# Kernel optimization log

Hardware: AMD Instinct MI355X
Metric: run time of the kernel (lower is better)

## Reference

```python
import jax, jax.numpy as jnp
from jax import lax
import numpy as np

D_MODEL = 1024
BATCH = 32
SEQ = 2048
DEPTH = 1
DEC_BATCH = 16
DEC_SEQ = 16
PAST_LEN = 4096

CHUNK = 64
HEAD_DIM = 64
H_A = 8
H_B = 8
W_A = H_A * HEAD_DIM
W_B = H_B * HEAD_DIM
BAND_CHUNKS = 8
BAND_PAST = BAND_CHUNKS * CHUNK
BAND_LEN = BAND_PAST + CHUNK
MAX_REL = 128
Q_BLOCK = 128
PLE_DIM = 256
PEER_HEADS = 8
PEER_DK = 128
N_KEYS = 128
N_EXPERTS = N_KEYS * N_KEYS
PEER_TOPK = 16
PEER_TOKEN_BLOCK = 256
RMS_EPS = 1e-6
FORGET_BIAS_INIT = 3.0
IN_W = 3 * W_A + H_A + 3 * W_B + 2 * D_MODEL
IN_SPLITS = [int(s) for s in np.cumsum([W_A, W_A, W_A, H_A, W_B, W_B, W_B, D_MODEL])]


def rms_norm(x, g):
    xf = x.astype(jnp.float32)
    y = xf * lax.rsqrt(jnp.mean(xf * xf, axis=-1, keepdims=True) + RMS_EPS)
    return (y * g.astype(jnp.float32)).astype(x.dtype)


def mixer_projections(h, g_mix, w_in, b_f, qn_a, kn_a, qn_b, kn_b):
    B, T, _ = h.shape
    n1 = rms_norm(h, g_mix)
    z = n1 @ w_in
    qa, ka, va, fl, qb, kb, vb, ga, gb = jnp.split(z, IN_SPLITS, axis=-1)
    qa = rms_norm(qa.reshape(B, T, H_A, HEAD_DIM), qn_a)
    ka = rms_norm(ka.reshape(B, T, H_A, HEAD_DIM), kn_a)
    va = va.reshape(B, T, H_A, HEAD_DIM)
    qb = rms_norm(qb.reshape(B, T, H_B, HEAD_DIM), qn_b)
    kb = rms_norm(kb.reshape(B, T, H_B, HEAD_DIM), kn_b)
    vb = vb.reshape(B, T, H_B, HEAD_DIM)
    log_f = jax.nn.log_sigmoid(fl.astype(jnp.float32) + b_f.astype(jnp.float32))
    return qa, ka, va, log_f, qb, kb, vb, jax.nn.sigmoid(ga), jax.nn.sigmoid(gb)


def forgetting_attention_prompt(q, k, v, log_f):
    B, T, H, Dh = q.shape
    c = jnp.cumsum(log_f, axis=1)
    cT = c.transpose(0, 2, 1)
    nb = T // Q_BLOCK
    qb = q.reshape(B, nb, Q_BLOCK, H, Dh).transpose(1, 0, 2, 3, 4)
    cb = cT.reshape(B, H, nb, Q_BLOCK).transpose(2, 0, 1, 3)
    kpos = jnp.arange(T)
    scale = HEAD_DIM ** -0.5

    def block(args):
        i, qi, ci = args
        s = jnp.einsum('bqhd,bkhd->bhqk', qi, k).astype(jnp.float32) * scale
        s = s + ci[..., None] - cT[:, :, None, :]
        qpos = i * Q_BLOCK + jnp.arange(Q_BLOCK)
        s = jnp.where(kpos[None, :] <= qpos[:, None], s, -jnp.inf)
        p = jax.nn.softmax(s, axis=-1).astype(v.dtype)
        return jnp.einsum('bhqk,bkhd->bqhd', p, v)

    out = lax.map(block, (jnp.arange(nb), qb, cb))
    return out.transpose(1, 0, 2, 3, 4).reshape(B, T, H * Dh)


def forgetting_attention_sample(q, k_new, v_new, logf_new, k_cache, v_cache, logf_cache):
    B, n, H, Dh = q.shape
    P = k_cache.shape[1]
    k = jnp.concatenate([k_cache.astype(k_new.dtype), k_new], axis=1)
    v = jnp.concatenate([v_cache.astype(v_new.dtype), v_new], axis=1)
    c = jnp.cumsum(jnp.concatenate([logf_cache.astype(jnp.float32), logf_new], axis=1), axis=1)
    cT = c.transpose(0, 2, 1)
    s = jnp.einsum('bqhd,bkhd->bhqk', q, k).astype(jnp.float32) * (HEAD_DIM ** -0.5)
    s = s + cT[:, :, P:, None] - cT[:, :, None, :]
    mask = jnp.arange(P + n)[None, :] <= (P + jnp.arange(n))[:, None]
    s = jnp.where(mask, s, -jnp.inf)
    p = jax.nn.softmax(s, axis=-1).astype(v.dtype)
    return jnp.einsum('bhqk,bkhd->bqhd', p, v).reshape(B, n, H * Dh)


def rel_bias_lookup(rel_bias, rel):
    idx = jnp.clip(rel, -MAX_REL, MAX_REL) + MAX_REL
    return rel_bias[:, idx].astype(jnp.float32)


def chunk_band_prompt(q, k, v, rel_bias):
    B, T, H, Dh = q.shape
    nc = T // CHUNK
    kp = jnp.pad(k, ((0, 0), (BAND_PAST, 0), (0, 0), (0, 0)))
    vp = jnp.pad(v, ((0, 0), (BAND_PAST, 0), (0, 0), (0, 0)))
    qc = q.reshape(B, nc, CHUNK, H, Dh).transpose(1, 0, 2, 3, 4)
    i = jnp.arange(CHUNK)
    j = jnp.arange(BAND_LEN)
    bias = rel_bias_lookup(rel_bias, (j[None, :] - BAND_PAST) - i[:, None])
    scale = HEAD_DIM ** -0.5

    def chunk(args):
        c, qi = args
        kb = lax.dynamic_slice_in_dim(kp, c * CHUNK, BAND_LEN, axis=1)
        vb = lax.dynamic_slice_in_dim(vp, c * CHUNK, BAND_LEN, axis=1)
        s = jnp.einsum('bqhd,bkhd->bhqk', qi, kb).astype(jnp.float32) * scale + bias
        s = jnp.where(j >= BAND_PAST - c * CHUNK, s, -jnp.inf)
        p = jax.nn.softmax(s, axis=-1).astype(vb.dtype)
        return jnp.einsum('bhqk,bkhd->bqhd', p, vb)

    out = lax.map(chunk, (jnp.arange(nc), qc))
    return out.transpose(1, 0, 2, 3, 4).reshape(B, T, H * Dh)


def chunk_band_sample(q, k_new, v_new, k_cache, v_cache, rel_bias):
    B, n, H, Dh = q.shape
    L = k_cache.shape[1]
    k = jnp.concatenate([k_cache.astype(k_new.dtype), k_new], axis=1)
    v = jnp.concatenate([v_cache.astype(v_new.dtype), v_new], axis=1)
    i = jnp.arange(n)
    j = jnp.arange(L + n)
    bias = rel_bias_lookup(rel_bias, (j[None, :] - L) - i[:, None])
    s = jnp.einsum('bqhd,bkhd->bhqk', q, k).astype(jnp.float32) * (HEAD_DIM ** -0.5) + bias
    p = jax.nn.softmax(s, axis=-1).astype(v.dtype)
    return jnp.einsum('bhqk,bkhd->bqhd', p, v).reshape(B, n, H * Dh)


def peer_ffn(x, w_q, sub_keys, u, v):
    T, D = x.shape
    pad = (-T) % PEER_TOKEN_BLOCK
    xb = jnp.pad(x, ((0, pad), (0, 0))).reshape(-1, PEER_TOKEN_BLOCK, D)

    def block(xi):
        t = xi.shape[0]
        q = (xi @ w_q).reshape(t, PEER_HEADS, 2, PEER_DK // 2)
        s = jnp.einsum('thpc,hpnc->thpn', q, sub_keys).astype(jnp.float32)
        top_s, top_i = lax.top_k(s, PEER_TOPK)
        cand_s = (top_s[:, :, 0, :, None] + top_s[:, :, 1, None, :]).reshape(t, PEER_HEADS, PEER_TOPK * PEER_TOPK)
        cand_i = (top_i[:, :, 0, :, None] * N_KEYS + top_i[:, :, 1, None, :]).reshape(t, PEER_HEADS, PEER_TOPK * PEER_TOPK)
        best_s, pos = lax.top_k(cand_s, PEER_TOPK)
        idx = jnp.take_along_axis(cand_i, pos, axis=-1)
        g = jax.nn.softmax(best_s, axis=-1)
        hid = jax.nn.gelu(jnp.einsum('thkd,td->thk', u[idx], xi).astype(jnp.float32))
        wgt = (g * hid).astype(xi.dtype)
        return jnp.einsum('thk,thkd->td', wgt, v[idx])

    return lax.map(block, xb).reshape(-1, D)[:T]


def merge_and_channel(h, ya, yb, ga, gb, p_l, w_up_a, w_up_b, w_out, g_ffn, peer_wq, peer_subkeys,
                      peer_u, peer_v, g_ple, w_ple_gate, w_ple_proj):
    merged = ga * (ya @ w_up_a) + gb * (yb @ w_up_b)
    h = h + merged @ w_out
    B, T, D = h.shape
    n2 = rms_norm(h, g_ffn)
    h = h + peer_ffn(n2.reshape(B * T, D), peer_wq, peer_subkeys, peer_u, peer_v).reshape(B, T, D)
    gate = jax.nn.sigmoid(rms_norm(h, g_ple) @ w_ple_gate)
    return h + gate * (p_l @ w_ple_proj)


def setup_inputs(seed: int = 0) -> dict:
    key = jax.random.key(seed)
    ks = jax.random.split(key, 28)
    nrm = lambda k, shape, s=1.0: jax.random.normal(k, shape, jnp.float32) * s
    lb = min(BAND_PAST, PAST_LEN)
    return {
        "x_prompt": nrm(ks[0], (BATCH, SEQ, D_MODEL)),
        "x_sample": nrm(ks[1], (DEC_BATCH, DEC_SEQ, D_MODEL)),
        "cache_a_k": nrm(ks[2], (DEPTH, DEC_BATCH, PAST_LEN, H_A, HEAD_DIM)),
        "cache_a_v": nrm(ks[3], (DEPTH, DEC_BATCH, PAST_LEN, H_A, HEAD_DIM)),
        "cache_a_logf": jax.nn.log_sigmoid(nrm(ks[4], (DEPTH, DEC_BATCH, PAST_LEN, H_A)) + FORGET_BIAS_INIT),
        "cache_b_k": nrm(ks[5], (DEPTH, DEC_BATCH, lb, H_B, HEAD_DIM)),
        "cache_b_v": nrm(ks[6], (DEPTH, DEC_BATCH, lb, H_B, HEAD_DIM)),
        "p_prompt": nrm(ks[7], (DEPTH, BATCH, SEQ, PLE_DIM)),
        "p_sample": nrm(ks[8], (DEPTH, DEC_BATCH, DEC_SEQ, PLE_DIM)),
        "g_mix": 1.0 + nrm(ks[9], (DEPTH, D_MODEL), 0.02),
        "w_in": nrm(ks[10], (DEPTH, D_MODEL, IN_W), D_MODEL ** -0.5),
        "b_f": FORGET_BIAS_INIT + nrm(ks[11], (DEPTH, H_A), 0.1),
        "qn_a": 1.0 + nrm(ks[12], (DEPTH, HEAD_DIM), 0.02),
        "kn_a": 1.0 + nrm(ks[13], (DEPTH, HEAD_DIM), 0.02),
        "qn_b": 1.0 + nrm(ks[14], (DEPTH, HEAD_DIM), 0.02),
        "kn_b": 1.0 + nrm(ks[15], (DEPTH, HEAD_DIM), 0.02),
        "rel_bias_b": nrm(ks[16], (DEPTH, H_B, 2 * MAX_REL + 1), 0.1),
        "w_up_a": nrm(ks[17], (DEPTH, W_A, D_MODEL), W_A ** -0.5),
        "w_up_b": nrm(ks[18], (DEPTH, W_B, D_MODEL), W_B ** -0.5),
        "w_out": nrm(ks[19], (DEPTH, D_MODEL, D_MODEL), D_MODEL ** -0.5),
        "g_ffn": 1.0 + nrm(ks[20], (DEPTH, D_MODEL), 0.02),
        "peer_wq": nrm(ks[21], (DEPTH, D_MODEL, PEER_HEADS * PEER_DK), D_MODEL ** -0.5),
        "peer_subkeys": nrm(ks[22], (DEPTH, PEER_HEADS, 2, N_KEYS, PEER_DK // 2), (PEER_DK // 2) ** -0.5),
        "peer_u": nrm(ks[23], (DEPTH, N_EXPERTS, D_MODEL), D_MODEL ** -0.5),
        "peer_v": nrm(ks[24], (DEPTH, N_EXPERTS, D_MODEL), 0.25),
        "g_ple": 1.0 + nrm(ks[25], (DEPTH, D_MODEL), 0.02),
        "w_ple_gate": nrm(ks[26], (DEPTH, D_MODEL, D_MODEL), D_MODEL ** -0.5),
        "w_ple_proj": nrm(ks[27], (DEPTH, PLE_DIM, D_MODEL), PLE_DIM ** -0.5),
    }


def reference(x_prompt, x_sample, cache_a_k, cache_a_v, cache_a_logf, cache_b_k, cache_b_v, p_prompt, p_sample,
              g_mix, w_in, b_f, qn_a, kn_a, qn_b, kn_b, rel_bias_b, w_up_a, w_up_b, w_out, g_ffn,
              peer_wq, peer_subkeys, peer_u, peer_v, g_ple, w_ple_gate, w_ple_proj):
    hp, hs = x_prompt, x_sample
    akp, avp, afp, bkp, bvp = [], [], [], [], []
    aks, avs, afs, bks, bvs = [], [], [], [], []
    for l in range(DEPTH):
        proj = (g_mix[l], w_in[l], b_f[l], qn_a[l], kn_a[l], qn_b[l], kn_b[l])
        chan = (w_up_a[l], w_up_b[l], w_out[l], g_ffn[l], peer_wq[l], peer_subkeys[l], peer_u[l], peer_v[l],
                g_ple[l], w_ple_gate[l], w_ple_proj[l])
        qa, ka, va, lf, qb, kb, vb, ga, gb = mixer_projections(hp, *proj)
        ya = forgetting_attention_prompt(qa, ka, va, lf)
        yb = chunk_band_prompt(qb, kb, vb, rel_bias_b[l])
        hp = merge_and_channel(hp, ya, yb, ga, gb, p_prompt[l], *chan)
        akp.append(ka); avp.append(va); afp.append(lf)
        bkp.append(kb[:, -BAND_PAST:]); bvp.append(vb[:, -BAND_PAST:])
        qa, ka, va, lf, qb, kb, vb, ga, gb = mixer_projections(hs, *proj)
        ya = forgetting_attention_sample(qa, ka, va, lf, cache_a_k[l], cache_a_v[l], cache_a_logf[l])
        yb = chunk_band_sample(qb, kb, vb, cache_b_k[l], cache_b_v[l], rel_bias_b[l])
        hs = merge_and_channel(hs, ya, yb, ga, gb, p_sample[l], *chan)
        aks.append(ka); avs.append(va); afs.append(lf); bks.append(kb); bvs.append(vb)
    return (hp, hs,
            jnp.stack(akp), jnp.stack(avp), jnp.stack(afp), jnp.stack(bkp), jnp.stack(bvp),
# ... rest of the reference not shown
```

## Files before the change

### kernel.hip

```cpp
#include <hip/hip_runtime.h>
#include <hip/hip_cooperative_groups.h>
#include <cstdio>
namespace cg = cooperative_groups;

typedef unsigned short u16;
typedef unsigned int u32;
typedef short bf16x8 __attribute__((ext_vector_type(8)));
typedef short s16x4 __attribute__((ext_vector_type(4)));
typedef float f32x4 __attribute__((ext_vector_type(4)));
typedef unsigned int u32x4 __attribute__((ext_vector_type(4)));
typedef unsigned int u32x2 __attribute__((ext_vector_type(2)));
typedef __bf16 bf16x2_t __attribute__((ext_vector_type(2)));

#define DI __device__ __forceinline__
#define LAUNDER(x) asm volatile("" : "+v"(x))

constexpr int TP = 65536, TS = 256, TT = TP + TS;
constexpr float LOG2E = 1.4426950408889634f;
constexpr float EPS = 1e-6f;
constexpr float U_SCALE = 1024.f, V_SCALE = 128.f;

constexpr size_t O_AK_P = 67371008, O_AV_P = 100925440, O_AF_P = 134479872, O_BK_P = 135004160,
                 O_BV_P = 143392768, O_AK_S = 151781376, O_AV_S = 151912448, O_AF_S = 152043520,
                 O_BK_S = 152045568, O_BV_S = 152176640;
// ... 638 lines not shown
#pragma unroll
  for (int dt = 0; dt < 4; dt++)
#pragma unroll
    for (int j = 0; j < 4; j++) comb[(w * 16 + r) * 68 + dt * 16 + quad * 4 + j] = st.o[dt][j];
  if (quad == 0) {
    comb[(w * 16 + r) * 68 + 64] = st.m;
    comb[(w * 16 + r) * 68 + 65] = lt;
  }
  __syncthreads();
  if (w == 0) {
    float mw[4], M = -1e30f;
#pragma unroll
    for (int i = 0; i < 4; i++) { mw[i] = comb[(i * 16 + r) * 68 + 64]; M = fmaxf(M, mw[i]); }
    float Ls = 0.f, scl[4];
#pragma unroll
    for (int i = 0; i < 4; i++) { scl[i] = __builtin_amdgcn_exp2f(mw[i] - M); Ls += scl[i] * comb[(i * 16 + r) * 68 + 65]; }
    const float inv = 1.f / Ls;
#pragma unroll
    for (int dt = 0; dt < 4; dt++) {
      float ov[4];
#pragma unroll
      for (int j = 0; j < 4; j++) {
        float a = 0.f;
#pragma unroll
        for (int i = 0; i < 4; i++) a += scl[i] * comb[(i * 16 + r) * 68 + dt * 16 + quad * 4 + j];
        ov[j] = a * inv;
      }
      *(u32x2*)(Y + (tokbase + r) * 512 + h * 64 + dt * 16 + quad * 4) = (u32x2){pack2(ov[0], ov[1]), pack2(ov[2], ov[3])};
    }
  }
}

DI void phase2(const Params& P, char* smem) {
  constexpr int N_SA = 128, N_PA = 8192, N_PB = 8192, N_SB = 128;
  for (int it = blockIdx.x; it < N_SA + N_PA + N_PB + N_SB; it += gridDim.x) {
    int u = it;
    if (u < N_SA) { attn_sample_item<0>(P, smem, u >> 3, u & 7); continue; }
    u -= N_SA;
    if (u < N_PA) { int qt = 31 - (u >> 8), bh = u & 255; attn_prompt_item<0>(P, smem, bh >> 3, bh & 7, qt); continue; }
    u -= N_PA;
    if (u < N_PB) { int qt = 31 - (u >> 8), bh = u & 255; attn_prompt_item<1>(P, smem, bh >> 3, bh & 7, qt); continue; }
    u -= N_PB;
    attn_sample_item<1>(P, smem, u >> 3, u & 7);
  }
}

DI void phase3_tile(const Params& P, int mt, int nt, char* smem) {
  const int tid = threadIdx.x, lane = tid & 63, w = tid >> 6, wm = w >> 1, wn = w & 1, r = lane & 15, quad = lane >> 4;
  const int m0 = mt * 128, n0 = nt * 128;
  char* ws = P.ws;
  const u16* YA = (const u16*)(ws + W_XB);
  const u16* YB = YA + (size_t)TT * 512;
  const u16* GA = (const u16*)(ws + W_GA);
  const u16* GB = (const u16*)(ws + W_GB);
  u16* MRG = (u16*)(ws + W_QKV);
  f32x4 acc[4][4];
  zero_acc(acc);
  gemm_mainloop(YA + (size_t)m0 * 512, 512, (const u16*)(ws + W_WUPA) + (size_t)n0 * 512, 512, 512, (u16*)smem, acc);
  float* Cs = (float*)smem;
  const int c4 = tid & 31, rsub = tid >> 5;
  const size_t tofs = (size_t)m0 * 1024 + n0 + c4 * 4;
  stage_acc(acc, Cs);
#pragma unroll 4
  for (int p = 0; p < 16; p++) {
    const int row = p * 8 + rsub;
    const f32x4 v = *(const f32x4*)(Cs + row * CSTR + c4 * 4);
    const f32x4 gv = unpack4(*(const u32x2*)(GA + tofs + (size_t)row * 1024));
    *(u32x2*)(MRG + tofs + (size_t)row * 1024) = pack4(v * gv);
  }
  zero_acc(acc);
  gemm_mainloop(YB + (size_t)m0 * 512, 512, (const u16*)(ws + W_WUPB) + (size_t)n0 * 512, 512, 512, (u16*)smem, acc);
  stage_acc(acc, Cs);
#pragma unroll 4
  for (int p = 0; p < 16; p++) {
    const int row = p * 8 + rsub;
    const f32x4 v = *(const f32x4*)(Cs + row * CSTR + c4 * 4);
    const f32x4 gv = unpack4(*(const u32x2*)(GB + tofs + (size_t)row * 1024));
    const f32x4 m1 = unpack4(*(const u32x2*)(MRG + tofs + (size_t)row * 1024));
    *(u32x2*)(MRG + tofs + (size_t)row * 1024) = pack4(m1 + v * gv);
  }
}

DI void phase4_tile(const Params& P, int mt, int nt, char* smem) {
  const int tid = threadIdx.x, lane = tid & 63, w = tid >> 6, wm = w >> 1, wn = w & 1, r = lane & 15, quad = lane >> 4;
  const int m0 = mt * 128, n0 = nt * 128;
  char* ws = P.ws;
  const u16* MRG = (const u16*)(ws + W_QKV);
  u16* H1B = (u16*)(ws + W_QKV + SZ_ACT);
  float* SSQ2 = (float*)(ws + W_SSQ2);
  f32x4 acc[4][4];
  zero_acc(acc);
  gemm_mainloop(MRG + (size_t)m0 * 1024, 1024, (const u16*)(ws + W_WOUT) + (size_t)n0 * 1024, 1024, 1024, (u16*)smem, acc);
  const float* xb = m0 < TP ? P.x_p : P.x_s - (size_t)TP * 1024;
  float* Cs = (float*)smem;
  const int c4 = tid & 31, rsub = tid >> 5;
  const size_t tofs = (size_t)m0 * 1024 + n0 + c4 * 4;
  stage_acc(acc, Cs);
#pragma unroll 4
  for (int p = 0; p < 16; p++) {
    const int row = p * 8 + rsub;
    const f32x4 v = *(const f32x4*)(Cs + row * CSTR + c4 * 4);
    const f32x4 h1 = *(const f32x4*)(xb + tofs + (size_t)row * 1024) + v;
    *(f32x4*)(P.out + tofs + (size_t)row * 1024) = h1;
    *(u32x2*)(H1B + tofs + (size_t)row * 1024) = pack4(h1);
    float ss = h1.x * h1.x + h1.y * h1.y + h1.z * h1.z + h1.w * h1.w;
    ss += __shfl_xor(ss, 1);
    ss += __shfl_xor(ss, 2);
    ss += __shfl_xor(ss, 4);
    ss += __shfl_xor(ss, 8);
    ss += __shfl_xor(ss, 16);
    if (c4 == 0) SSQ2[(size_t)(m0 + row) * 16 + nt] = ss;
  }
}

DI void phase5_tile(const Params& P, int mt, int nt, char* smem) {
  const int tid = threadIdx.x, lane = tid & 63, w = tid >> 6, wm = w >> 1, wn = w & 1, r = lane & 15, quad = lane >> 4;
  const int m0 = mt * 128, n0 = nt * 128;
  char* ws = P.ws;
  const u16* H1B = (const u16*)(ws + W_QKV + SZ_ACT);
  u16* QP = (u16*)(ws + W_QKV + 2 * SZ_ACT);
  const float* SSQ2 = (const float*)(ws + W_SSQ2);
  float* rs_s = (float*)(smem + RS_OFF);
  __syncthreads();
  if (tid < 128) {
    float s = 0.f;
#pragma unroll
    for (int i = 0; i < 8; i++) s += SSQ2[(size_t)(m0 + tid) * 16 + i];
    rs_s[tid] = rsqrtf(s * (1.f / 1024.f) + EPS);
  }
  f32x4 acc[4][4];
  zero_acc(acc);
  gemm_mainloop(H1B + (size_t)m0 * 1024, 1024, (const u16*)(ws + W_WQ) + (size_t)n0 * 1024, 1024, 1024, (u16*)smem, acc);
  float* Cs = (float*)smem;
  const int c4 = tid & 31, rsub = tid >> 5;
  const size_t tofs = (size_t)m0 * 1024 + n0 + c4 * 4;
  stage_acc(acc, Cs);
#pragma unroll 4
  for (int p = 0; p < 16; p++) {
    const int row = p * 8 + rsub;
    const f32x4 v = *(const f32x4*)(Cs + row * CSTR + c4 * 4) * rs_s[row];
    *(u32x2*)(QP + tofs + (size_t)row * 1024) = pack4(v);
  }
}

DI void bitonic_merge16(u32 (&L)[16]) {
#pragma unroll
  for (int st = 8; st >= 1; st >>= 1)
#pragma unroll
    for (int i = 0; i < 16; i++)
      if ((i & st) == 0) { u32 hi = max(L[i], L[i + st]); u32 lo = min(L[i], L[i + st]); L[i] = hi; L[i + st] = lo; }
}
DI void phase6a_unit(const Params& P, int unit, char* smem) {
  const int tid = threadIdx.x, lane = tid & 63, w = tid >> 6, r = lane & 15, quad = lane >> 4;
  char* ws = P.ws;
  const u16* QP = (const u16*)(ws + W_QKV + 2 * SZ_ACT);
  const u16* SK = (const u16*)(ws + W_SK);
  u16* IDXo = (u16*)(ws + W_IDX);
  float* Go = (float*)(ws + W_G);
  float* sc = (float*)smem;
  u32* hl = (u32*)smem;
  u32* xl = (u32*)smem + 256 * 17;
  u32* lists = (u32*)(smem + 128 * 129 * 4);
  unsigned char* tabi = (unsigned char*)(smem + 128 * 129 * 4 + 128 * 17 * 4);
  unsigned char* tabj = tabi + 64;
  const int tok0 = unit * 64;
  __syncthreads();
  if (tid == 0) {
    int c = 0;
    for (int i = 0; i < 16; i++)
      for (int j = i + 1; j < 16; j++)
        if ((i + 1) * (j + 1) <= 16) { tabi[c] = (unsigned char)i; tabj[c] = (unsigned char)j; tabi[32 + c] = (unsigned char)j; tabj[32 + c] = (unsigned char)i; c++; }
    tabi[23] = 0; tabj[23] = 0; tabi[24] = 1; tabj[24] = 1;
    tabi[55] = 2; tabj[55] = 2; tabi[56] = 3; tabj[56] = 3;
  }
  for (int h = 0; h < 8; h++) {
#pragma unroll
    for (int p = 0; p < 2; p++) {
      const int hp = h * 2 + p;
      bf16x8 qf[2];
#pragma unroll
      for (int ks = 0; ks < 2; ks++)
        qf[ks] = *(const bf16x8*)(QP + (size_t)(tok0 + w * 16 + r) * 1024 + hp * 64 + ks * 32 + quad * 8);
#pragma unroll
      for (int nt = 0; nt < 8; nt++) {
        f32x4 a4 = (f32x4){0.f, 0.f, 0.f, 0.f};
#pragma unroll
        for (int ks = 0; ks < 2; ks++) {
          bf16x8 kf = *(const bf16x8*)(SK + (size_t)(hp * 128 + nt * 16 + r) * 64 + ks * 32 + quad * 8);
          a4 = mfma16(kf, qf[ks], a4);
        }
        float* d = sc + (p * 64 + w * 16 + r) * 129 + nt * 16 + quad * 4;
        d[0] = a4[0]; d[1] = a4[1]; d[2] = a4[2]; d[3] = a4[3];
      }
    }
    __syncthreads();
    u32 L[16];
    {
#pragma unroll
      for (int s = 0; s < 16; s++) L[s] = 0u;
      const int inst = tid & 127, half = tid >> 7;
      const float* row = sc + inst * 129 + half * 64;
#pragma unroll 4
      for (int i = 0; i < 64; i++) {
        u32 k = (mono(row[i]) & ~127u) | (u32)(half * 64 + i);
        insert16(L, k);
      }
    }
    __syncthreads();
#pragma unroll
    for (int s = 0; s < 16; s++) hl[tid * 17 + s] = L[s];
    __syncthreads();
    if (tid < 128) {
      u32 M[16];
#pragma unroll
      for (int s = 0; s < 16; s++) M[s] = max(L[s], hl[(tid + 128) * 17 + 15 - s]);
      bitonic_merge16(M);
#pragma unroll
      for (int s = 0; s < 16; s++) lists[tid * 17 + s] = M[s];
    }
    __syncthreads();
    if (tid < 128) {
      const int tok = tid & 63;
      const bool part = tid >= 64;
      float fa[16], fb[16];
#pragma unroll
      for (int s = 0; s < 16; s++) {
        const float va = unmono(lists[tok * 17 + s] & ~127u);
        const float vb = unmono(lists[(64 + tok) * 17 + s] & ~127u);
        fa[s] = part ? vb : va;
        fb[s] = part ? va : vb;
      }
      u32 L2[16];
#pragma unroll
      for (int s = 0; s < 16; s++) L2[s] = 0u;
      const u32 cbase = part ? 32u : 0u;
      {
        int c = 0;
#pragma unroll
        for (int i = 0; i < 16; i++)
#pragma unroll
          for (int j = i + 1; j < 16; j++)
            if ((i + 1) * (j + 1) <= 16) {
              insert16(L2, (mono(fa[i] + fb[j]) & ~63u) | (cbase + (u32)c));
              c++;
            }
      }
      insert16(L2, (mono(part ? fa[2] + fb[2] : fa[0] + fb[0]) & ~63u) | (cbase + 23u));
      insert16(L2, (mono(part ? fa[3] + fb[3] : fa[1] + fb[1]) & ~63u) | (cbase + 24u));
#pragma unroll
      for (int s = 0; s < 16; s++) xl[tid * 17 + s] = L2[s];
    }
    __syncthreads();
    if (tid < 64) {
      float val[16];
      u32 idx[16];
      float mx = -1e30f;
#pragma unroll
      for (int s = 0; s < 16; s++) {
        const u32 m = max(xl[tid * 17 + s], xl[(tid + 64) * 17 + 15 - s]);
        const u32 sl = m & 63u;
        const int i = tabi[sl], j = tabj[sl];
        const u32 au = lists[tid * 17 + i], bu = lists[(64 + tid) * 17 + j];
        val[s] = unmono(au & ~127u) + unmono(bu & ~127u);
        idx[s] = (au & 127u) * 128u + (bu & 127u);
        mx = fmaxf(mx, val[s]);
      }
      float sum = 0.f;
#pragma unroll
      for (int s = 0; s < 16; s++) { val[s] = __expf(val[s] - mx); sum += val[s]; }
      const float inv = 1.f / sum;
      const size_t so = ((size_t)(tok0 + tid) * 8 + h) * 16;
      {
        u32* ib = (u32*)(IDXo + (size_t)(tok0 + tid) * 128 + h * 2);
#pragma unroll
        for (int gg = 0; gg < 8; gg++) ib[gg * 8] = idx[gg] | (idx[gg + 8] << 16);
      }
#pragma unroll
      for (int s = 0; s < 4; s++)
        *(f32x4*)(Go + so + s * 4) = (f32x4){val[s * 4] * inv, val[s * 4 + 1] * inv, val[s * 4 + 2] * inv, val[s * 4 + 3] * inv};
    }
    __syncthreads();
  }
}

typedef float f32x2 __attribute__((ext_vector_type(2)));
DI float dot4_fp8(u32 w, float x0, float x1, float x2, float x3, float acc) {
  f32x2 lo = __builtin_amdgcn_cvt_pk_f32_fp8((int)w, false);
  f32x2 hi = __builtin_amdgcn_cvt_pk_f32_fp8((int)w, true);
  acc = fmaf(lo[0], x0, acc);
  acc = fmaf(lo[1], x1, acc);
  acc = fmaf(hi[0], x2, acc);
  acc = fmaf(hi[1], x3, acc);
  return acc;
}
DI void axpy4_fp8(u32 w, float wgt, float& o0, float& o1, float& o2, float& o3) {
  f32x2 lo = __builtin_amdgcn_cvt_pk_f32_fp8((int)w, false);
  f32x2 hi = __builtin_amdgcn_cvt_pk_f32_fp8((int)w, true);
  o0 = fmaf(wgt, lo[0], o0);
  o1 = fmaf(wgt, lo[1], o1);
  o2 = fmaf(wgt, hi[0], o2);
  o3 = fmaf(wgt, hi[1], o3);
}

DI void phase6b1(const Params& P) {
  const int lane = threadIdx.x & 63, g = lane >> 3, c = lane & 7;
  const int x = blockIdx.x & 7;
  const int wg = (blockIdx.x >> 3) * 4 + (threadIdx.x >> 6), nwg = (gridDim.x >> 3) * 4;
  char* ws = P.ws;
  const u16* H1B = (const u16*)(ws + W_QKV + SZ_ACT);
  const unsigned char* U8 = (const unsigned char*)(ws + W_UB) + ((size_t)x << 21) + c * 16;
  const u16* IDX = (const u16*)(ws + W_IDX) + g * 16;
  float* PH = ph_slice(ws, x) + g;
  int t = wg;
  u32x4 ea = (u32x4){0u, 0u, 0u, 0u}, eb = ea;
  if (t < TT) {
    ea = *(const u32x4*)(IDX + (size_t)t * 128);
    eb = *(const u32x4*)(IDX + (size_t)t * 128 + 8);
  }
  while (t < TT) {
    u32x4 ua[16];
    {
      const u32 ev[8] = {ea.x, ea.y, ea.z, ea.w, eb.x, eb.y, eb.z, eb.w};
#pragma unroll
      for (int i = 0; i < 8; i++) {
        ua[2 * i] = *(const u32x4*)(U8 + (size_t)(ev[i] & 0xffffu) * 128);
        ua[2 * i + 1] = *(const u32x4*)(U8 + (size_t)(ev[i] >> 16) * 128);
      }
    }
    const u32x4 xa = *(const u32x4*)(H1B + (size_t)t * 1024 + x * 128 + c * 16);
    const u32x4 xb = *(const u32x4*)(H1B + (size_t)t * 1024 + x * 128 + c * 16 + 8);
    const int tn = t + nwg;
    if (tn < TT) {
      ea = *(const u32x4*)(IDX + (size_t)tn * 128);
      eb = *(const u32x4*)(IDX + (size_t)tn * 128 + 8);
    }
    float xf[16];
    xf[0] = __uint_as_float(xa.x << 16); xf[1] = __uint_as_float(xa.x & 0xffff0000u);
    xf[2] = __uint_as_float(xa.y << 16); xf[3] = __uint_as_float(xa.y & 0xffff0000u);
    xf[4] = __uint_as_float(xa.z << 16); xf[5] = __uint_as_float(xa.z & 0xffff0000u);
    xf[6] = __uint_as_float(xa.w << 16); xf[7] = __uint_as_float(xa.w & 0xffff0000u);
    xf[8] = __uint_as_float(xb.x << 16); xf[9] = __uint_as_float(xb.x & 0xffff0000u);
    xf[10] = __uint_as_float(xb.y << 16); xf[11] = __uint_as_float(xb.y & 0xffff0000u);
    xf[12] = __uint_as_float(xb.z << 16); xf[13] = __uint_as_float(xb.z & 0xffff0000u);
    xf[14] = __uint_as_float(xb.w << 16); xf[15] = __uint_as_float(xb.w & 0xffff0000u);
    float p[16];
#pragma unroll
    for (int i = 0; i < 16; i++) {
      float a = dot4_fp8(ua[i].x, xf[0], xf[1], xf[2], xf[3], 0.f);
      a = dot4_fp8(ua[i].y, xf[4], xf[5], xf[6], xf[7], a);
      a = dot4_fp8(ua[i].z, xf[8], xf[9], xf[10], xf[11], a);
      a = dot4_fp8(ua[i].w, xf[12], xf[13], xf[14], xf[15], a);
      p[i] = a;
    }
#pragma unroll
    for (int i = 0; i < 8; i++) { float keep = (c & 4) ? p[i + 8] : p[i]; float send = (c & 4) ? p[i] : p[i + 8]; p[i] = keep + __shfl_xor(send, 4); }
#pragma unroll
    for (int i = 0; i < 4; i++) { float keep = (c & 2) ? p[i + 4] : p[i]; float send = (c & 2) ? p[i] : p[i + 4]; p[i] = keep + __shfl_xor(send, 2); }
#pragma unroll
    for (int i = 0; i < 2; i++) { float keep = (c & 1) ? p[i + 2] : p[i]; float send = (c & 1) ? p[i] : p[i + 2]; p[i] = keep + __shfl_xor(send, 1); }
    const int it0 = 2 * (c & 1) + 4 * ((c >> 1) & 1) + 8 * ((c >> 2) & 1);
    float* pr = PH + (size_t)t * 128;
    pr[it0 * 8] = p[0];
    pr[(it0 + 1) * 8] = p[1];
    t = tn;
  }
}

DI void phase6w(const Params& P) {
  const int lane = threadIdx.x & 63;
  const int gw = blockIdx.x * 4 + (threadIdx.x >> 6), nw = gridDim.x * 4;
  char* ws = P.ws;
  float* G = (float*)(ws + W_G);
  const float* SSQ2 = (const float*)(ws + W_SSQ2);
  for (int t = gw; t < TT; t += nw) {
    float ssq = lane < 8 ? SSQ2[(size_t)t * 16 + lane] : 0.f;
    float h0 = 0.f, h1v = 0.f;
    {
      const float* ph = (const float*)(ws + W_XB) + (size_t)t * 128 + lane;
#pragma unroll
      for (int xs = 0; xs < 4; xs++) { h0 += ph[(size_t)xs * (SZ_PH / 4)]; h1v += ph[(size_t)xs * (SZ_PH / 4) + 64]; }
      ph = (const float*)(ws + W_GB) + (size_t)t * 128 + lane;
#pragma unroll
      for (int xs = 0; xs < 4; xs++) { h0 += ph[(size_t)xs * (SZ_PH / 4)]; h1v += ph[(size_t)xs * (SZ_PH / 4) + 64]; }
    }
    const float g0 = G[(size_t)t * 128 + lane];
    const float g1 = G[(size_t)t * 128 + 64 + lane];
    const float rs2 = rsqrtf(wave_sum(ssq) * (1.f / 1024.f) + EPS);
    const float w0 = g0 * gelu_tanh(rs2 * (1.f / U_SCALE) * h0) * (1.f / V_SCALE);
    const float w1 = g1 * gelu_tanh(rs2 * (1.f / U_SCALE) * h1v) * (1.f / V_SCALE);
    G[(size_t)t * 128 + (lane & 7) * 16 + (lane >> 3)] = w0;
    G[(size_t)t * 128 + (lane & 7) * 16 + 8 + (lane >> 3)] = w1;
  }
}

DI void phase6b2(const Params& P) {
  const int lane = threadIdx.x & 63, g = lane >> 3, c = lane & 7, w = threadIdx.x >> 6;
  const int x = blockIdx.x & 7;
  const int wg = (blockIdx.x >> 3) * 4 + w, nwg = (gridDim.x >> 3) * 4;
  char* ws = P.ws;
  u16* H1B = (u16*)(ws + W_QKV + SZ_ACT);
  const unsigned char* V8 = (const unsigned char*)(ws + W_VB) + ((size_t)x << 21) + c * 16;
  const u16* IDX = (const u16*)(ws + W_IDX) + g * 16;
  const float* WG = (const float*)(ws + W_G) + g * 16;
  float* SSQ3 = (float*)(ws + W_SSQ3);
  const int col = x * 128 + c * 16 + 2 * (g & 1) + 4 * ((g >> 1) & 1) + 8 * ((g >> 2) & 1);
  int t = wg;
  u32x4 ea = (u32x4){0u, 0u, 0u, 0u}, eb = ea;
  f32x4 wq[4];
#pragma unroll
  for (int i = 0; i < 4; i++) wq[i] = (f32x4){0.f, 0.f, 0.f, 0.f};
  if (t < TT) {
    ea = *(const u32x4*)(IDX + (size_t)t * 128);
    eb = *(const u32x4*)(IDX + (size_t)t * 128 + 8);
#pragma unroll
    for (int i = 0; i < 4; i++) wq[i] = *(const f32x4*)(WG + (size_t)t * 128 + i * 4);
  }
  while (t < TT) {
    u32x4 va[16];
    {
      const u32 ev[8] = {ea.x, ea.y, ea.z, ea.w, eb.x, eb.y, eb.z, eb.w};
#pragma unroll
      for (int i = 0; i < 8; i++) {
        va[2 * i] = *(const u32x4*)(V8 + (size_t)(ev[i] & 0xffffu) * 128);
        va[2 * i + 1] = *(const u32x4*)(V8 + (size_t)(ev[i] >> 16) * 128);
      }
    }
    const float wgt[16] = {wq[0].x, wq[0].y, wq[0].z, wq[0].w, wq[1].x, wq[1].y, wq[1].z, wq[1].w,
                           wq[2].x, wq[2].y, wq[2].z, wq[2].w, wq[3].x, wq[3].y, wq[3].z, wq[3].w};
    float* hp = P.out + (size_t)t * 1024 + col;
    const f32x2 hv = *(const f32x2*)hp;
    const int tn = t + nwg;
    if (tn < TT) {
      ea = *(const u32x4*)(IDX + (size_t)tn * 128);
      eb = *(const u32x4*)(IDX + (size_t)tn * 128 + 8);
#pragma unroll
      for (int i = 0; i < 4; i++) wq[i] = *(const f32x4*)(WG + (size_t)tn * 128 + i * 4);
    }
    float o[16];
#pragma unroll
    for (int i = 0; i < 16; i++) o[i] = 0.f;
#pragma unroll
    for (int i = 0; i < 16; i++) {
      u32 r0 = va[i].x, r1 = va[i].y, r2 = va[i].z, r3 = va[i].w;
      asm volatile("" : "+v"(r0), "+v"(r1), "+v"(r2), "+v"(r3) : "v"(o[0]), "v"(o[15]));
      axpy4_fp8(r0, wgt[i], o[0], o[1], o[2], o[3]);
      axpy4_fp8(r1, wgt[i], o[4], o[5], o[6], o[7]);
      axpy4_fp8(r2, wgt[i], o[8], o[9], o[10], o[11]);
      axpy4_fp8(r3, wgt[i], o[12], o[13], o[14], o[15]);
    }
#pragma unroll
    for (int i = 0; i < 8; i++) { float keep = (g & 4) ? o[i + 8] : o[i]; float send = (g & 4) ? o[i] : o[i + 8]; o[i] = keep + __shfl_xor(send, 32); }
#pragma unroll
    for (int i = 0; i < 4; i++) { float keep = (g & 2) ? o[i + 4] : o[i]; float send = (g & 2) ? o[i] : o[i + 4]; o[i] = keep + __shfl_xor(send, 16); }
#pragma unroll
    for (int i = 0; i < 2; i++) { float keep = (g & 1) ? o[i + 2] : o[i]; float send = (g & 1) ? o[i] : o[i + 2]; o[i] = keep + __shfl_xor(send, 8); }
    const float a0 = hv.x + o[0], a1 = hv.y + o[1];
    *(f32x2*)hp = (f32x2){a0, a1};
    *(u32*)(H1B + (size_t)t * 1024 + col) = pack2(a0, a1);
    const float ss = wave_sum(a0 * a0 + a1 * a1);
    if (lane == 0) SSQ3[(size_t)t * 8 + x] = ss;
    t = tn;
  }
}

DI void phase7_tile(const Params& P, int mt, int nt, char* smem) {
  const int tid = threadIdx.x, lane = tid & 63, w = tid >> 6, wm = w >> 1, wn = w & 1, r = lane & 15, quad = lane >> 4;
  const int m0 = mt * 128, n0 = nt * 128;
  char* ws = P.ws;
  const u16* H2B = (const u16*)(ws + W_QKV + SZ_ACT);
  const u16* PB = (const u16*)(ws + W_PB);
  const float* SSQ3 = (const float*)(ws + W_SSQ3);
  float* rs_s = (float*)(smem + RS_OFF);
  __syncthreads();
  if (tid < 128) {
    float q = 0.f;
#pragma unroll
    for (int i = 0; i < 8; i++) q += SSQ3[(size_t)(m0 + tid) * 8 + i];
    rs_s[tid] = rsqrtf(q * (1.f / 1024.f) + EPS);
  }
  u16* PJ = (u16*)(ws + W_QKV);
  f32x4 acc[4][4];
  zero_acc(acc);
  gemm_mainloop(PB + (size_t)m0 * 256, 256, (const u16*)(ws + W_WPP) + (size_t)n0 * 256, 256, 256, (u16*)smem, acc);
  float* Cs = (float*)smem;
  const int c4 = tid & 31, rsub = tid >> 5;
  const size_t tofs = (size_t)m0 * 1024 + n0 + c4 * 4;
  stage_acc(acc, Cs);
#pragma unroll 4
  for (int p = 0; p < 16; p++) {
    const int row = p * 8 + rsub;
    *(u32x2*)(PJ + tofs + (size_t)row * 1024) = pack4(*(const f32x4*)(Cs + row * CSTR + c4 * 4));
  }
  zero_acc(acc);
  gemm_mainloop(H2B + (size_t)m0 * 1024, 1024, (const u16*)(ws + W_WG) + (size_t)n0 * 1024, 1024, 1024, (u16*)smem, acc);
  stage_acc(acc, Cs);
#pragma unroll 4
  for (int p = 0; p < 16; p++) {
    const int row = p * 8 + rsub;
    const f32x4 v = *(const f32x4*)(Cs + row * CSTR + c4 * 4) * rs_s[row];
    const f32x4 pj = unpack4(*(const u32x2*)(PJ + tofs + (size_t)row * 1024));
    const f32x4 h2 = *(const f32x4*)(P.out + tofs + (size_t)row * 1024);
    const f32x4 gate = (f32x4){sigmoidf_(v.x), sigmoidf_(v.y), sigmoidf_(v.z), sigmoidf_(v.w)};
    *(f32x4*)(P.out + tofs + (size_t)row * 1024) = h2 + gate * pj;
  }
}

#define GEMM_TILES(NT, FN)                                                              \
  {                                                                                     \
    for (int t = blockIdx.x; t < 2 * (NT); t += gridDim.x) FN(P, 512 + t / (NT), t % (NT), smem); \
    const int x_ = blockIdx.x & 7, bpx_ = gridDim.x >> 3;                               \
    constexpr int NG_ = (NT) / 8;                                                       \
    for (int s_ = blockIdx.x >> 3; s_ < 64 * 8 * NG_; s_ += bpx_) {                     \
      const int R_ = s_ >> 6, q_ = s_ & 63;                                             \
      const int mg_ = R_ / NG_, ng_ = R_ % NG_;                                         \
      FN(P, ((mg_ * 8 + (q_ >> 3)) << 3) + x_, ng_ * 8 + (q_ & 7), smem);               \
    }                                                                                   \
  }

__global__ void __launch_bounds__(256, 2) fwd_megakernel(Params P) {
  __shared__ __attribute__((aligned(16))) char smem[SMEM_BYTES];
  cg::grid_group grid = cg::this_grid();
  phase0(P, smem);
  grid.sync();
  phase1_scans(P);
  GEMM_TILES(40, phase1_tile)
  grid.sync();
  phase2(P, smem);
  grid.sync();
  GEMM_TILES(8, phase3_tile)
  grid.sync();
  GEMM_TILES(8, phase4_tile)
  grid.sync();
  GEMM_TILES(8, phase5_tile)
  grid.sync();
  for (int t = blockIdx.x; t < TT / 64; t += gridDim.x) phase6a_unit(P, t, smem);
  grid.sync();
  phase6b1(P);
  grid.sync();
  phase6w(P);
  grid.sync();
  phase6b2(P);
  grid.sync();
  GEMM_TILES(8, phase7_tile)
}

extern "C" void kernel_launch(void* const* d_in, const int* in_sizes, int n_in, void* d_out, int out_size, void* d_ws,
                              size_t ws_size, hipStream_t stream) {
  static int grid_blocks = 0;
  if (!grid_blocks) {
    int dev = 0, cus = 0, per_cu = 0;
    hipGetDevice(&dev);
    hipDeviceGetAttribute(&cus, hipDeviceAttributeMultiprocessorCount, dev);
    hipOccupancyMaxActiveBlocksPerMultiprocessor(&per_cu, fwd_megakernel, 256, 0);
    if (per_cu > 2) per_cu = 2;
    if (per_cu < 1) per_cu = 1;
    grid_blocks = cus * per_cu;
  }
  if (ws_size < W_END) { fprintf(stderr, "workspace too small: %zu < %zu\n", ws_size, (size_t)W_END); return; }
  Params p{};
  const float** pf = (const float**)&p;
  for (int i = 0; i < 28; i++) pf[i] = (const float*)d_in[i];
  p.out = (float*)d_out;
  p.ws = (char*)d_ws;
  void* args[] = {&p};
  hipError_t e = hipLaunchCooperativeKernel((void*)fwd_megakernel, dim3(grid_blocks), dim3(256), args, 0, stream);
  if (e != hipSuccess) fprintf(stderr, "cooperative launch failed: %s (grid %d)\n", hipGetErrorString(e), grid_blocks);
}
```

Measured before the change: 5.953 ms.

## Double-buffer PEER expert row gathers across tokens and store expert weights as bf16

The PEER up and down phases now keep two register row sets and gather the expert rows for the next token while computing the current one. Token indices are clamped so the loop needs no bounds checks, and the final odd iteration has its stores masked. The expert weight buffer is written and read as bf16 instead of fp32, which halves that traffic at some precision cost. Holding two row sets doubles register use for the gathered rows, which may reduce occupancy.

```diff
diff --git a/kernel.hip b/kernel.hip
--- a/kernel.hip
+++ b/kernel.hip
@@ -964,67 +964,81 @@
   o3 = fmaf(wgt, hi[1], o3);
 }
 
+struct RowSet { u32x4 r[16]; };
+DI void gather_rows(RowSet& R, const unsigned char* base, u32 lofs, u32x4 ea, u32x4 eb) {
+  const u32 ev[8] = {ea.x, ea.y, ea.z, ea.w, eb.x, eb.y, eb.z, eb.w};
+#pragma unroll
+  for (int i = 0; i < 8; i++) {
+    R.r[2 * i] = *(const u32x4*)(base + (((ev[i] & 0xffffu) << 7) + lofs));
+    R.r[2 * i + 1] = *(const u32x4*)(base + (((ev[i] >> 16) << 7) + lofs));
+  }
+}
+DI void b1_compute(const RowSet& R, u32x4 xa, u32x4 xb, float* pr, int c, bool valid) {
+  float xf[16];
+  xf[0] = __uint_as_float(xa.x << 16); xf[1] = __uint_as_float(xa.x & 0xffff0000u);
+  xf[2] = __uint_as_float(xa.y << 16); xf[3] = __uint_as_float(xa.y & 0xffff0000u);
+  xf[4] = __uint_as_float(xa.z << 16); xf[5] = __uint_as_float(xa.z & 0xffff0000u);
+  xf[6] = __uint_as_float(xa.w << 16); xf[7] = __uint_as_float(xa.w & 0xffff0000u);
+  xf[8] = __uint_as_float(xb.x << 16); xf[9] = __uint_as_float(xb.x & 0xffff0000u);
+  xf[10] = __uint_as_float(xb.y << 16); xf[11] = __uint_as_float(xb.y & 0xffff0000u);
+  xf[12] = __uint_as_float(xb.z << 16); xf[13] = __uint_as_float(xb.z & 0xffff0000u);
+  xf[14] = __uint_as_float(xb.w << 16); xf[15] = __uint_as_float(xb.w & 0xffff0000u);
+  float p[16];
+#pragma unroll
+  for (int i = 0; i < 16; i++) {
+    float a = dot4_fp8(R.r[i].x, xf[0], xf[1], xf[2], xf[3], 0.f);
+    a = dot4_fp8(R.r[i].y, xf[4], xf[5], xf[6], xf[7], a);
+    a = dot4_fp8(R.r[i].z, xf[8], xf[9], xf[10], xf[11], a);
+    a = dot4_fp8(R.r[i].w, xf[12], xf[13], xf[14], xf[15], a);
+    p[i] = a;
+  }
+#pragma unroll
+  for (int i = 0; i < 8; i++) { float keep = (c & 4) ? p[i + 8] : p[i]; float send = (c & 4) ? p[i] : p[i + 8]; p[i] = keep + __shfl_xor(send, 4); }
+#pragma unroll
+  for (int i = 0; i < 4; i++) { float keep = (c & 2) ? p[i + 4] : p[i]; float send = (c & 2) ? p[i] : p[i + 4]; p[i] = keep + __shfl_xor(send, 2); }
+#pragma unroll
+  for (int i = 0; i < 2; i++) { float keep = (c & 1) ? p[i + 2] : p[i]; float send = (c & 1) ? p[i] : p[i + 2]; p[i] = keep + __shfl_xor(send, 1); }
+  const int it0 = 2 * (c & 1) + 4 * ((c >> 1) & 1) + 8 * ((c >> 2) & 1);
+  if (valid) {
+    pr[it0 * 8] = p[0];
+    pr[(it0 + 1) * 8] = p[1];
+  }
+}
 DI void phase6b1(const Params& P) {
   const int lane = threadIdx.x & 63, g = lane >> 3, c = lane & 7;
   const int x = blockIdx.x & 7;
   const int wg = (blockIdx.x >> 3) * 4 + (threadIdx.x >> 6), nwg = (gridDim.x >> 3) * 4;
   char* ws = P.ws;
-  const u16* H1B = (const u16*)(ws + W_QKV + SZ_ACT);
-  const unsigned char* U8 = (const unsigned char*)(ws + W_UB) + ((size_t)x << 21) + c * 16;
+  const u16* H1B = (const u16*)(ws + W_QKV + SZ_ACT) + x * 128 + c * 16;
+  const unsigned char* U8 = (const unsigned char*)(ws + W_UB) + ((size_t)x << 21);
+  const u32 lofs = c * 16;
   const u16* IDX = (const u16*)(ws + W_IDX) + g * 16;
   float* PH = ph_slice(ws, x) + g;
-  int t = wg;
-  u32x4 ea = (u32x4){0u, 0u, 0u, 0u}, eb = ea;
-  if (t < TT) {
-    ea = *(const u32x4*)(IDX + (size_t)t * 128);
-    eb = *(const u32x4*)(IDX + (size_t)t * 128 + 8);
-  }
-  while (t < TT) {
-    u32x4 ua[16];
-    {
-      const u32 ev[8] = {ea.x, ea.y, ea.z, ea.w, eb.x, eb.y, eb.z, eb.w};
-#pragma unroll
-      for (int i = 0; i < 8; i++) {
-        ua[2 * i] = *(const u32x4*)(U8 + (size_t)(ev[i] & 0xffffu) * 128);
-        ua[2 * i + 1] = *(const u32x4*)(U8 + (size_t)(ev[i] >> 16) * 128);
-      }
-    }
-    const u32x4 xa = *(const u32x4*)(H1B + (size_t)t * 1024 + x * 128 + c * 16);
-    const u32x4 xb = *(const u32x4*)(H1B + (size_t)t * 1024 + x * 128 + c * 16 + 8);
-    const int tn = t + nwg;
-    if (tn < TT) {
-      ea = *(const u32x4*)(IDX + (size_t)tn * 128);
-      eb = *(const u32x4*)(IDX + (size_t)tn * 128 + 8);
-    }
-    float xf[16];
-    xf[0] = __uint_as_float(xa.x << 16); xf[1] = __uint_as_float(xa.x & 0xffff0000u);
-    xf[2] = __uint_as_float(xa.y << 16); xf[3] = __uint_as_float(xa.y & 0xffff0000u);
-    xf[4] = __uint_as_float(xa.z << 16); xf[5] = __uint_as_float(xa.z & 0xffff0000u);
-    xf[6] = __uint_as_float(xa.w << 16); xf[7] = __uint_as_float(xa.w & 0xffff0000u);
-    xf[8] = __uint_as_float(xb.x << 16); xf[9] = __uint_as_float(xb.x & 0xffff0000u);
-    xf[10] = __uint_as_float(xb.y << 16); xf[11] = __uint_as_float(xb.y & 0xffff0000u);
-    xf[12] = __uint_as_float(xb.z << 16); xf[13] = __uint_as_float(xb.z & 0xffff0000u);
-    xf[14] = __uint_as_float(xb.w << 16); xf[15] = __uint_as_float(xb.w & 0xffff0000u);
-    float p[16];
-#pragma unroll
-    for (int i = 0; i < 16; i++) {
-      float a = dot4_fp8(ua[i].x, xf[0], xf[1], xf[2], xf[3], 0.f);
-      a = dot4_fp8(ua[i].y, xf[4], xf[5], xf[6], xf[7], a);
-      a = dot4_fp8(ua[i].z, xf[8], xf[9], xf[10], xf[11], a);
-      a = dot4_fp8(ua[i].w, xf[12], xf[13], xf[14], xf[15], a);
-      p[i] = a;
-    }
-#pragma unroll
-    for (int i = 0; i < 8; i++) { float keep = (c & 4) ? p[i + 8] : p[i]; float send = (c & 4) ? p[i] : p[i + 8]; p[i] = keep + __shfl_xor(send, 4); }
-#pragma unroll
-    for (int i = 0; i < 4; i++) { float keep = (c & 2) ? p[i + 4] : p[i]; float send = (c & 2) ? p[i] : p[i + 4]; p[i] = keep + __shfl_xor(send, 2); }
-#pragma unroll
-    for (int i = 0; i < 2; i++) { float keep = (c & 1) ? p[i + 2] : p[i]; float send = (c & 1) ? p[i] : p[i + 2]; p[i] = keep + __shfl_xor(send, 1); }
-    const int it0 = 2 * (c & 1) + 4 * ((c >> 1) & 1) + 8 * ((c >> 2) & 1);
-    float* pr = PH + (size_t)t * 128;
-    pr[it0 * 8] = p[0];
-    pr[(it0 + 1) * 8] = p[1];
-    t = tn;
+  const int n = (TT - wg + nwg - 1) / nwg;
+#define TOK(i) min(wg + (i) * nwg, TT - 1)
+  int t0 = TOK(0), t1 = TOK(1);
+  u32x4 eA0 = *(const u32x4*)(IDX + (size_t)t0 * 128), eA1 = *(const u32x4*)(IDX + (size_t)t0 * 128 + 8);
+  u32x4 eB0 = *(const u32x4*)(IDX + (size_t)t1 * 128), eB1 = *(const u32x4*)(IDX + (size_t)t1 * 128 + 8);
+  RowSet RA, RB;
+  gather_rows(RA, U8, lofs, eA0, eA1);
+  u32x4 xA0 = *(const u32x4*)(H1B + (size_t)t0 * 1024), xA1 = *(const u32x4*)(H1B + (size_t)t0 * 1024 + 8);
+#pragma unroll 1
+  for (int i = 0; i < n; i += 2) {
+    gather_rows(RB, U8, lofs, eB0, eB1);
+    const u32x4 xB0 = *(const u32x4*)(H1B + (size_t)t1 * 1024), xB1 = *(const u32x4*)(H1B + (size_t)t1 * 1024 + 8);
+    const int t2 = TOK(i + 2);
+    eA0 = *(const u32x4*)(IDX + (size_t)t2 * 128);
+    eA1 = *(const u32x4*)(IDX + (size_t)t2 * 128 + 8);
+    b1_compute(RA, xA0, xA1, PH + (size_t)t0 * 128, c, true);
+    gather_rows(RA, U8, lofs, eA0, eA1);
+    xA0 = *(const u32x4*)(H1B + (size_t)t2 * 1024);
+    xA1 = *(const u32x4*)(H1B + (size_t)t2 * 1024 + 8);
+    const int t3 = TOK(i + 3);
+    eB0 = *(const u32x4*)(IDX + (size_t)t3 * 128);
+    eB1 = *(const u32x4*)(IDX + (size_t)t3 * 128 + 8);
+    b1_compute(RB, xB0, xB1, PH + (size_t)t1 * 128, c, i + 1 < n);
+    t0 = t2;
+    t1 = t3;
   }
 }
 
@@ -1050,79 +1064,81 @@
     const float rs2 = rsqrtf(wave_sum(ssq) * (1.f / 1024.f) + EPS);
     const float w0 = g0 * gelu_tanh(rs2 * (1.f / U_SCALE) * h0) * (1.f / V_SCALE);
     const float w1 = g1 * gelu_tanh(rs2 * (1.f / U_SCALE) * h1v) * (1.f / V_SCALE);
-    G[(size_t)t * 128 + (lane & 7) * 16 + (lane >> 3)] = w0;
-    G[(size_t)t * 128 + (lane & 7) * 16 + 8 + (lane >> 3)] = w1;
-  }
-}
-
+    u16* wrow = (u16*)(G + (size_t)t * 128);
+    wrow[(lane & 7) * 16 + (lane >> 3)] = f2bf(w0);
+    wrow[(lane & 7) * 16 + 8 + (lane >> 3)] = f2bf(w1);
+  }
+}
+
+DI void b2_compute(const RowSet& R, u32x4 w0, u32x4 w1, float* hp, u16* hb, float* sq, int g, int lane, bool valid) {
+  const f32x2 hv = *(const f32x2*)hp;
+  const u32 wv[8] = {w0.x, w0.y, w0.z, w0.w, w1.x, w1.y, w1.z, w1.w};
+  float o[16];
+#pragma unroll
+  for (int i = 0; i < 16; i++) o[i] = 0.f;
+#pragma unroll
+  for (int i = 0; i < 16; i++) {
+    u32 r0 = R.r[i].x, r1 = R.r[i].y, r2 = R.r[i].z, r3 = R.r[i].w;
+    asm volatile("" : "+v"(r0), "+v"(r1), "+v"(r2), "+v"(r3) : "v"(o[0]), "v"(o[15]));
+    const float wgt = (i & 1) ? __uint_as_float(wv[i >> 1] & 0xffff0000u) : __uint_as_float(wv[i >> 1] << 16);
+    axpy4_fp8(r0, wgt, o[0], o[1], o[2], o[3]);
+    axpy4_fp8(r1, wgt, o[4], o[5], o[6], o[7]);
+    axpy4_fp8(r2, wgt, o[8], o[9], o[10], o[11]);
+    axpy4_fp8(r3, wgt, o[12], o[13], o[14], o[15]);
+  }
+#pragma unroll
+  for (int i = 0; i < 8; i++) { float keep = (g & 4) ? o[i + 8] : o[i]; float send = (g & 4) ? o[i] : o[i + 8]; o[i] = keep + __shfl_xor(send, 32); }
+#pragma unroll
+  for (int i = 0; i < 4; i++) { float keep = (g & 2) ? o[i + 4] : o[i]; float send = (g & 2) ? o[i] : o[i + 4]; o[i] = keep + __shfl_xor(send, 16); }
+#pragma unroll
+  for (int i = 0; i < 2; i++) { float keep = (g & 1) ? o[i + 2] : o[i]; float send = (g & 1) ? o[i] : o[i + 2]; o[i] = keep + __shfl_xor(send, 8); }
+  const float a0 = hv.x + o[0], a1 = hv.y + o[1];
+  const float ss = wave_sum(a0 * a0 + a1 * a1);
+  if (valid) {
+    *(f32x2*)hp = (f32x2){a0, a1};
+    *(u32*)hb = pack2(a0, a1);
+    if (lane == 0) *sq = ss;
+  }
+}
 DI void phase6b2(const Params& P) {
   const int lane = threadIdx.x & 63, g = lane >> 3, c = lane & 7, w = threadIdx.x >> 6;
   const int x = blockIdx.x & 7;
   const int wg = (blockIdx.x >> 3) * 4 + w, nwg = (gridDim.x >> 3) * 4;
   char* ws = P.ws;
-  u16* H1B = (u16*)(ws + W_QKV + SZ_ACT);
-  const unsigned char* V8 = (const unsigned char*)(ws + W_VB) + ((size_t)x << 21) + c * 16;
+  const int col = x * 128 + c * 16 + 2 * (g & 1) + 4 * ((g >> 1) & 1) + 8 * ((g >> 2) & 1);
+  u16* H1B = (u16*)(ws + W_QKV + SZ_ACT) + col;
+  float* OUT = P.out + col;
+  const unsigned char* V8 = (const unsigned char*)(ws + W_VB) + ((size_t)x << 21);
+  const u32 lofs = c * 16;
   const u16* IDX = (const u16*)(ws + W_IDX) + g * 16;
-  const float* WG = (const float*)(ws + W_G) + g * 16;
-  float* SSQ3 = (float*)(ws + W_SSQ3);
-  const int col = x * 128 + c * 16 + 2 * (g & 1) + 4 * ((g >> 1) & 1) + 8 * ((g >> 2) & 1);
-  int t = wg;
-  u32x4 ea = (u32x4){0u, 0u, 0u, 0u}, eb = ea;
-  f32x4 wq[4];
-#pragma unroll
-  for (int i = 0; i < 4; i++) wq[i] = (f32x4){0.f, 0.f, 0.f, 0.f};
-  if (t < TT) {
-    ea = *(const u32x4*)(IDX + (size_t)t * 128);
-    eb = *(const u32x4*)(IDX + (size_t)t * 128 + 8);
-#pragma unroll
-    for (int i = 0; i < 4; i++) wq[i] = *(const f32x4*)(WG + (size_t)t * 128 + i * 4);
-  }
-  while (t < TT) {
-    u32x4 va[16];
-    {
-      const u32 ev[8] = {ea.x, ea.y, ea.z, ea.w, eb.x, eb.y, eb.z, eb.w};
-#pragma unroll
-      for (int i = 0; i < 8; i++) {
-        va[2 * i] = *(const u32x4*)(V8 + (size_t)(ev[i] & 0xffffu) * 128);
-        va[2 * i + 1] = *(const u32x4*)(V8 + (size_t)(ev[i] >> 16) * 128);
-      }
-    }
-    const float wgt[16] = {wq[0].x, wq[0].y, wq[0].z, wq[0].w, wq[1].x, wq[1].y, wq[1].z, wq[1].w,
-                           wq[2].x, wq[2].y, wq[2].z, wq[2].w, wq[3].x, wq[3].y, wq[3].z, wq[3].w};
-    float* hp = P.out + (size_t)t * 1024 + col;
-    const f32x2 hv = *(const f32x2*)hp;
-    const int tn = t + nwg;
-    if (tn < TT) {
-      ea = *(const u32x4*)(IDX + (size_t)tn * 128);
-      eb = *(const u32x4*)(IDX + (size_t)tn * 128 + 8);
-#pragma unroll
-      for (int i = 0; i < 4; i++) wq[i] = *(const f32x4*)(WG + (size_t)tn * 128 + i * 4);
-    }
-    float o[16];
-#pragma unroll
-    for (int i = 0; i < 16; i++) o[i] = 0.f;
-#pragma unroll
-    for (int i = 0; i < 16; i++) {
-      u32 r0 = va[i].x, r1 = va[i].y, r2 = va[i].z, r3 = va[i].w;
-      asm volatile("" : "+v"(r0), "+v"(r1), "+v"(r2), "+v"(r3) : "v"(o[0]), "v"(o[15]));
-      axpy4_fp8(r0, wgt[i], o[0], o[1], o[2], o[3]);
-      axpy4_fp8(r1, wgt[i], o[4], o[5], o[6], o[7]);
-      axpy4_fp8(r2, wgt[i], o[8], o[9], o[10], o[11]);
-      axpy4_fp8(r3, wgt[i], o[12], o[13], o[14], o[15]);
-    }
-#pragma unroll
-    for (int i = 0; i < 8; i++) { float keep = (g & 4) ? o[i + 8] : o[i]; float send = (g & 4) ? o[i] : o[i + 8]; o[i] = keep + __shfl_xor(send, 32); }
-#pragma unroll
-    for (int i = 0; i < 4; i++) { float keep = (g & 2) ? o[i + 4] : o[i]; float send = (g & 2) ? o[i] : o[i + 4]; o[i] = keep + __shfl_xor(send, 16); }
-#pragma unroll
-    for (int i = 0; i < 2; i++) { float keep = (g & 1) ? o[i + 2] : o[i]; float send = (g & 1) ? o[i] : o[i + 2]; o[i] = keep + __shfl_xor(send, 8); }
-    const float a0 = hv.x + o[0], a1 = hv.y + o[1];
-    *(f32x2*)hp = (f32x2){a0, a1};
-    *(u32*)(H1B + (size_t)t * 1024 + col) = pack2(a0, a1);
-    const float ss = wave_sum(a0 * a0 + a1 * a1);
-    if (lane == 0) SSQ3[(size_t)t * 8 + x] = ss;
-    t = tn;
-  }
+  const u16* WG = (const u16*)(ws + W_G) + g * 16;
+  float* SSQ3 = (float*)(ws + W_SSQ3) + x;
+  const int n = (TT - wg + nwg - 1) / nwg;
+  int t0 = TOK(0), t1 = TOK(1);
+  u32x4 eA0 = *(const u32x4*)(IDX + (size_t)t0 * 128), eA1 = *(const u32x4*)(IDX + (size_t)t0 * 128 + 8);
+  u32x4 eB0 = *(const u32x4*)(IDX + (size_t)t1 * 128), eB1 = *(const u32x4*)(IDX + (size_t)t1 * 128 + 8);
+  RowSet RA, RB;
+  gather_rows(RA, V8, lofs, eA0, eA1);
+  u32x4 wA0 = *(const u32x4*)(WG + (size_t)t0 * 256), wA1 = *(const u32x4*)(WG + (size_t)t0 * 256 + 8);
+#pragma unroll 1
+  for (int i = 0; i < n; i += 2) {
+    gather_rows(RB, V8, lofs, eB0, eB1);
+    const u32x4 wB0 = *(const u32x4*)(WG + (size_t)t1 * 256), wB1 = *(const u32x4*)(WG + (size_t)t1 * 256 + 8);
+    const int t2 = TOK(i + 2);
+    eA0 = *(const u32x4*)(IDX + (size_t)t2 * 128);
+    eA1 = *(const u32x4*)(IDX + (size_t)t2 * 128 + 8);
+    b2_compute(RA, wA0, wA1, OUT + (size_t)t0 * 1024, H1B + (size_t)t0 * 1024, SSQ3 + (size_t)t0 * 8, g, lane, true);
+    gather_rows(RA, V8, lofs, eA0, eA1);
+    wA0 = *(const u32x4*)(WG + (size_t)t2 * 256);
+    wA1 = *(const u32x4*)(WG + (size_t)t2 * 256 + 8);
+    const int t3 = TOK(i + 3);
+    eB0 = *(const u32x4*)(IDX + (size_t)t3 * 128);
+    eB1 = *(const u32x4*)(IDX + (size_t)t3 * 128 + 8);
+    b2_compute(RB, wB0, wB1, OUT + (size_t)t1 * 1024, H1B + (size_t)t1 * 1024, SSQ3 + (size_t)t1 * 8, g, lane, i + 1 < n);
+    t0 = t2;
+    t1 = t3;
+  }
+#undef TOK
 }
 
 DI void phase7_tile(const Params& P, int mt, int nt, char* smem) {
```

New measurement: 5.745 ms. 3.5% less time.
